# Kernel optimization log

Hardware: AMD Instinct MI355X
Metric: run time of the kernel (lower is better)

The kernel has to match this reference:

```python
"""Hybrid bidirectional encoder block: parallel retention + short gated convolution branches.

One layer: h = RMSNorm(x). A single combined input projection of h yields the
columns for both mixers (retention q/k/v and SiLU gate; short-conv B, C, x and
SiLU gate) plus two per-channel merge-gate logits of width D_MODEL.
  Branch A: bidirectional multi-scale retention (RetNet) in chunkwise-recurrent
            form, rotary on q/k, learned per-head decay per direction, forward
            scan (inclusive of the diagonal) + backward scan (strict), summed,
            per-head RMS group norm, times SiLU gate.
  Branch B: y = B * conv3_centred(C * x_in), depthwise width-3, times SiLU gate.
Each branch is projected to D_MODEL, merged with sigmoid gates, then one output
projection; residual add. Final RMSNorm.
Input x: (BATCH, SEQ, D_MODEL) float32. Output: (BATCH, SEQ, D_MODEL).
"""
import jax, jax.numpy as jnp
from jax import lax
import numpy as np

D_MODEL = 2048
BATCH = 2
SEQ = 16384
DEPTH = 1

RET_HEADS = 8
RET_QK_DIM = 128
RET_V_DIM = 128
RET_QK_WIDTH = RET_HEADS * RET_QK_DIM
RET_WIDTH = RET_HEADS * RET_V_DIM
CONV_WIDTH = D_MODEL // 2
CONV_K = 3
CHUNK = 128
N_BRANCH = 2
ROPE_BASE = 10000.0
EPS = 1e-6
COL_SIZES = (RET_QK_WIDTH, RET_QK_WIDTH, RET_WIDTH, RET_WIDTH,
             CONV_WIDTH, CONV_WIDTH, CONV_WIDTH, CONV_WIDTH,
             N_BRANCH * D_MODEL)
COL_SPLITS = tuple(int(c) for c in np.cumsum(COL_SIZES)[:-1])
IN_COLS = int(sum(COL_SIZES))
BRANCH_WIDTH = RET_WIDTH


def rmsnorm(x, gain):
    xf = x.astype(jnp.float32)
    y = xf * lax.rsqrt(jnp.mean(xf * xf, axis=-1, keepdims=True) + EPS)
    return (y * gain.astype(jnp.float32)).astype(x.dtype)


def rotary(x):
    s, dh = x.shape[1], x.shape[-1]
    pos = jnp.arange(s, dtype=jnp.float32)
    inv_freq = ROPE_BASE ** (-jnp.arange(0, dh, 2, dtype=jnp.float32) / dh)
    ang = pos[:, None] * inv_freq[None, :]
    cos = jnp.cos(ang)[None, :, None, :]
    sin = jnp.sin(ang)[None, :, None, :]
    xf = x.astype(jnp.float32)
    x1, x2 = jnp.split(xf, 2, axis=-1)
    return jnp.concatenate([x1 * cos - x2 * sin, x2 * cos + x1 * sin], axis=-1)


def retention_dir(q, k, v, log_gamma, strict):
    """One-direction chunkwise retention: o_n = sum_{m<=n (or m<n)} gamma^(n-m) (q_n.k_m) v_m.
    q, k: (B, H, S, Dk); v: (B, H, S, Dv); log_gamma: (H,) float32."""
    b, h, s, dk = q.shape
    dv = v.shape[-1]
    n = s // CHUNK
    qc = q.reshape(b, h, n, CHUNK, dk)
    kc = k.reshape(b, h, n, CHUNK, dk)
    vc = v.reshape(b, h, n, CHUNK, dv)
    pos = jnp.arange(CHUNK, dtype=jnp.float32)
    diff = pos[:, None] - pos[None, :]
    mask = (diff > 0) if strict else (diff >= 0)
    lg = log_gamma[:, None, None]
    decay = jnp.where(mask[None], jnp.exp(jnp.where(mask, diff, 0.0)[None] * lg), 0.0)
    scores = jnp.einsum('bhncd,bhnld->bhncl', qc, kc) * decay[None, :, None]
    intra = jnp.einsum('bhncl,bhnle->bhnce', scores, vc)
    k_w = jnp.exp((CHUNK - pos)[None, :] * log_gamma[:, None])
    kv = jnp.einsum('bhncd,hc,bhnce->bhnde', kc, k_w, vc)
    chunk_decay = jnp.exp(CHUNK * log_gamma)[None, :, None, None]

    def step(state, kv_n):
        return chunk_decay * state + kv_n, state

    _, states = lax.scan(step, jnp.zeros((b, h, dk, dv), jnp.float32), jnp.moveaxis(kv, 2, 0))
    states = jnp.moveaxis(states, 0, 2)
    q_w = jnp.exp(pos[None, :] * log_gamma[:, None])
    cross = jnp.einsum('bhncd,hc,bhnde->bhnce', qc, q_w, states)
    return (intra + cross).reshape(b, h, s, dv)


def bidirectional_retention(q, k, v, logit_fwd, logit_bwd):
    lg_f = jax.nn.log_sigmoid(logit_fwd.astype(jnp.float32))
    lg_b = jax.nn.log_sigmoid(logit_bwd.astype(jnp.float32))
    fwd = retention_dir(q, k, v, lg_f, strict=False)
    flip = lambda t: jnp.flip(t, axis=2)
    bwd = flip(retention_dir(flip(q), flip(k), flip(v), lg_b, strict=True))
    return fwd + bwd


def short_conv_centred(u, w):
    rhs = w[:, None, :].astype(u.dtype)
    return lax.conv_general_dilated(
        u, rhs, window_strides=(1,), padding=[(CONV_K // 2, CONV_K // 2)],
        dimension_numbers=('NWC', 'WIO', 'NWC'), feature_group_count=u.shape[-1])


def setup_inputs(seed: int = 0) -> dict:
    key = jax.random.key(seed)
    ks = jax.random.split(key, 12)
    f32 = jnp.float32
    x = jax.random.normal(ks[0], (BATCH, SEQ, D_MODEL), f32)
    norm_gain = 1.0 + 0.02 * jax.random.normal(ks[1], (DEPTH, D_MODEL), f32)
    w_in = jax.random.normal(ks[2], (DEPTH, D_MODEL, IN_COLS), f32) * D_MODEL ** -0.5
    base_logit = jnp.log(2.0 ** (5.0 + jnp.arange(RET_HEADS, dtype=f32)) - 1.0)
    decay_logit_fwd = base_logit[None] + 0.1 * jax.random.normal(ks[3], (DEPTH, RET_HEADS), f32)
    decay_logit_bwd = base_logit[None] + 0.1 * jax.random.normal(ks[4], (DEPTH, RET_HEADS), f32)
    ret_gn_gain = 1.0 + 0.02 * jax.random.normal(ks[5], (DEPTH, RET_WIDTH), f32)
    conv_w = jax.random.normal(ks[6], (DEPTH, CONV_K, CONV_WIDTH), f32) * CONV_K ** -0.5
    w_branch = jax.random.normal(ks[7], (DEPTH, N_BRANCH, BRANCH_WIDTH, D_MODEL), f32) * BRANCH_WIDTH ** -0.5
    w_out = jax.random.normal(ks[8], (DEPTH, D_MODEL, D_MODEL), f32) * D_MODEL ** -0.5
    final_gain = 1.0 + 0.02 * jax.random.normal(ks[9], (D_MODEL,), f32)
    return {"x": x, "norm_gain": norm_gain, "w_in": w_in,
            "decay_logit_fwd": decay_logit_fwd, "decay_logit_bwd": decay_logit_bwd,
            "ret_gn_gain": ret_gn_gain, "conv_w": conv_w, "w_branch": w_branch,
            "w_out": w_out, "final_gain": final_gain}


def reference(x, norm_gain, w_in, decay_logit_fwd, decay_logit_bwd, ret_gn_gain,
              conv_w, w_branch, w_out, final_gain):
    b, s, _ = x.shape
    for layer in range(DEPTH):
        h = rmsnorm(x, norm_gain[layer])
        proj = jnp.einsum('bsd,df->bsf', h, w_in[layer])
        q, k, v, g_ret, c_b, c_c, c_x, g_conv, merge_logits = jnp.split(proj, COL_SPLITS, axis=-1)

        q = rotary(q.reshape(b, s, RET_HEADS, RET_QK_DIM))
        k = rotary(k.reshape(b, s, RET_HEADS, RET_QK_DIM)) * (RET_QK_DIM ** -0.5)
        v = v.reshape(b, s, RET_HEADS, RET_V_DIM).astype(jnp.float32)
        to_bhsd = lambda t: jnp.transpose(t, (0, 2, 1, 3))
        o = bidirectional_retention(to_bhsd(q), to_bhsd(k), to_bhsd(v),
                                    decay_logit_fwd[layer], decay_logit_bwd[layer])
        o = jnp.transpose(o, (0, 2, 1, 3))
        o = o * lax.rsqrt(jnp.mean(o * o, axis=-1, keepdims=True) + EPS)
        o = o.reshape(b, s, RET_WIDTH) * ret_gn_gain[layer].astype(jnp.float32)
        branch_ret = (o * jax.nn.silu(g_ret.astype(jnp.float32))).astype(x.dtype)

        conv = short_conv_centred(c_c * c_x, conv_w[layer])
        branch_conv = c_b * conv * jax.nn.silu(g_conv)

        branches = jnp.stack([branch_ret, branch_conv], axis=2)
        up = jnp.einsum('bsnf,nfd->bsnd', branches, w_branch[layer])
        gates = jax.nn.sigmoid(merge_logits.reshape(b, s, N_BRANCH, D_MODEL))
        merged = jnp.sum(gates * up, axis=2)
        out = jnp.einsum('bsd,de->bse', merged, w_out[layer])
        x = x + out.astype(x.dtype)
    return rmsnorm(x, final_gain)
```

## Files before the change

kernel.hip:

```cpp
#include <hip/hip_runtime.h>
#include <hip/hip_cooperative_groups.h>
#include <cstdio>
namespace cg = cooperative_groups;

#define LAS __attribute__((address_space(3)))
typedef unsigned short bf16_t;
typedef short bf16x8 __attribute__((ext_vector_type(8)));
typedef float f32x4 __attribute__((ext_vector_type(4)));
typedef unsigned u32x4 __attribute__((ext_vector_type(4)));
typedef unsigned u32x2 __attribute__((ext_vector_type(2)));

constexpr int T_TOK = 32768, DM = 2048, SEQ = 16384, NCOL = 12288;
constexpr size_t MiB = 1ull << 20;
constexpr size_t WS_H = 0, WS_KV = 0, WS_WIN = 128 * MiB, WS_WB = 176 * MiB, WS_WO = 184 * MiB, WS_COS = 192 * MiB, WS_SIN = 196 * MiB,
                 WS_Q = 200 * MiB, WS_K = 264 * MiB, WS_MERGED = 200 * MiB, WS_V = 328 * MiB, WS_SG = 392 * MiB, WS_UW = 456 * MiB, WS_ST = 456 * MiB,
                 WS_GATE = 584 * MiB, WS_BR = 840 * MiB, WS_SSQ = 968 * MiB, WS_LG = 972 * MiB, WS_END = 973 * MiB;
constexpr int LDS_BYTES = 147456;
constexpr int TS = 136;

struct Params {
    const float* x; const float* norm_gain; const float* w_in; const float* lg_f; const float* lg_b; const float* gn_gain;
    const float* conv_w; const float* w_branch; const float* w_out; const float* final_gain; float* out; unsigned char* ws;
};

typedef __bf16 bf16x2_t __attribute__((ext_vector_type(2)));
typedef float f32x2_t __attribute__((ext_vector_type(2)));
__device__ __forceinline__ unsigned cvt_pk_bf16(float lo, float hi) { f32x2_t v = {lo, hi}; bf16x2_t b = __builtin_convertvector(v, bf16x2_t); return __builtin_bit_cast(unsigned, b); }
__device__ __forceinline__ bf16_t f2bf(float f) { unsigned u = __float_as_uint(f); u += 0x7FFFu + ((u >> 16) & 1u); return (bf16_t)(u >> 16); }
__device__ __forceinline__ float bf_lo(unsigned w) { return __uint_as_float(w << 16); }
__device__ __forceinline__ float bf_hi(unsigned w) { return __uint_as_float(w & 0xffff0000u); }
__device__ __forceinline__ float sigmoidf_(float x) { return __builtin_amdgcn_rcpf(1.0f + __expf(-x)); }
__device__ __forceinline__ float log2_sigmoid(float x) { return -log1pf(expf(-x)) * 1.4426950408889634f; }

namespace pg8 {
constexpr int BM = 256, BK = 64, HALF = 128, HTB = HALF * BK * 2, STAGE_BYTES = 8 * HTB, NXCD = 8, WGM = 8;
__host__ __device__ __forceinline__ int lds_byte(int r, int c) { const int st = (r >> 4) * 2 + (c >> 5), rr = r & 15, cc = c & 31, ob = rr * 64 + cc * 2; return st * 1024 + (ob ^ (((ob >> 9) & 1) << 5)); }
__host__ __device__ __forceinline__ void stage_rc(int b, int& R, int& C) { const int st = b / 1024, sb = b % 1024, swz = sb ^ (((sb >> 9) & 1) << 5); R = (st >> 1) * 16 + swz / 64; C = (st & 1) * 32 + (swz % 64) / 2; }
__host__ __device__ __forceinline__ int perm32(int rho) { const int n = rho >> 4, i = rho & 15; return 8 * (i >> 2) + 4 * n + (i & 3); }

struct Unit { int pm, pn, z; };
struct Gemm { const bf16_t* A; const bf16_t* Bt; int M, N, K; size_t zA, zB; };

struct Order {
    int nM, nN, nwg, G, c, zsh;
    __device__ void init(int M, int N, int G_, int c_, int zsh_) { nM = M / BM; nN = N / BM; nwg = nM * nN; G = G_; c = c_; zsh = zsh_; }
    __device__ bool next(int i, Unit& u) const {
        const int ti = i >> zsh; u.z = i & ((1 << zsh) - 1);
        const long L = (long)ti * G + c; if (L >= nwg) return false;
        int wgid = (int)L; { const int q = nwg / NXCD, r = nwg % NXCD, xcd = wgid % NXCD, off = wgid / NXCD; wgid = (xcd < r ? xcd * (q + 1) : r * (q + 1) + (xcd - r) * q) + off; }
        const int nig = WGM * nN, gid = wgid / nig, fm = gid * WGM, gsz = (nM - fm) < WGM ? (nM - fm) : WGM;
        u.pm = fm + ((wgid % nig) % gsz); u.pn = (wgid % nig) / gsz; return true;
    }
};

template <class Epi>
__device__ __forceinline__ void gemm_phase(LAS unsigned char* lds, const Gemm g, const Order& S, const Epi& E) {
    const int tid = threadIdx.x, wid = __builtin_amdgcn_readfirstlane(tid >> 6), lane = tid & 63, wr = wid >> 2, wc = wid & 3, fr = lane & 15, fq = lane >> 4;
    const int K = g.K, nt = K / BK;
    unsigned voffA[2], voffB[2];
#pragma unroll
    for (int i = 0; i < 2; ++i) { int R, C; stage_rc(tid * 16 + i * 8192, R, C); const int Rb = Epi::PERM ? ((R & ~31) + perm32(R & 31)) : R;
        voffA[i] = (unsigned)(R * K + C) * 2u; voffB[i] = (unsigned)(Rb * K + C) * 2u; }
    const size_t kstep = (size_t)(BK * 2);
    const size_t hstep = (size_t)HALF * K * 2;
    const size_t tstep = 2 * hstep;
    const unsigned ldsw = (unsigned)wid * 1024u;
    const int aoff = lds_byte(wr * 64 + fr, fq * 8), boff = lds_byte(wc * 32 + fr, fq * 8);
#define PG8_SA(b, h) (((b) * 2 + (h)) * HTB)
#define PG8_SB(b, h) ((4 + (b) * 2 + (h)) * HTB)
#define PG8_STAGE(bufoff, gbase, voff) do { _Pragma("unroll") for (int _i = 0; _i < 2; ++_i) \
        __builtin_amdgcn_global_load_lds((const unsigned*)((const char*)(gbase) + (voff)[_i]), (LAS unsigned*)(lds + (bufoff) + ldsw + _i * 8192), 16, 0, 0); } while (0)
#define PG8_LDA(dst, b, h) do { _Pragma("unroll") for (int m = 0; m < 4; ++m) _Pragma("unroll") for (int k = 0; k < 2; ++k) dst[m][k] = *(const LAS bf16x8*)(lds + PG8_SA(b, h) + aoff + m * 2048 + k * 1024); } while (0)
#define PG8_LDB(dst, b, h) do { _Pragma("unroll") for (int n = 0; n < 2; ++n) _Pragma("unroll") for (int k = 0; k < 2; ++k) dst[n][k] = *(const LAS bf16x8*)(lds + PG8_SB(b, h) + boff + n * 2048 + k * 1024); } while (0)
#define PG8_MMA(ai, bj, At, Bt) do { __builtin_amdgcn_s_setprio(1); _Pragma("unroll") for (int m = 0; m < 4; ++m) _Pragma("unroll") for (int n = 0; n < 2; ++n) _Pragma("unroll") for (int k = 0; k < 2; ++k) \
        acc[ai][bj][m][n] = __builtin_amdgcn_mfma_f32_16x16x32_bf16(Bt[n][k], At[m][k], acc[ai][bj][m][n], 0, 0, 0); __builtin_amdgcn_s_setprio(0); } while (0)
#define PG8_WAIT_V(n) asm volatile("s_waitcnt vmcnt(" #n ")" ::: "memory")
#define PG8_WAIT_L(n) asm volatile("s_waitcnt lgkmcnt(" #n ")" ::: "memory")
#define PG8_BAR __builtin_amdgcn_s_barrier()
#define PG8_SCHED __builtin_amdgcn_sched_barrier(0)
    Unit cur, nxt; int ui = 0;
    if (!S.next(0, cur)) return;
    f32x4 acc[2][2][4][2];
#pragma unroll
    for (int a = 0; a < 2; ++a)
#pragma unroll
        for (int b = 0; b < 2; ++b)
#pragma unroll
            for (int m = 0; m < 4; ++m)
#pragma unroll
                for (int n = 0; n < 2; ++n) acc[a][b][m][n] = (f32x4){0.f, 0.f, 0.f, 0.f};
    bf16x8 At[4][2], B0[2][2], B1[2][2];
    const char* cA = (const char*)g.A + (size_t)cur.pm * tstep + (size_t)cur.z * g.zA; const char* cB = (const char*)g.Bt + (size_t)cur.pn * tstep + (size_t)cur.z * g.zB;
    PG8_STAGE(PG8_SB(0, 0), cB, voffB); PG8_STAGE(PG8_SA(0, 0), cA, voffA); PG8_STAGE(PG8_SB(0, 1), cB + hstep, voffB); PG8_STAGE(PG8_SA(0, 1), cA + hstep, voffA);
    if (wr == 1) PG8_BAR;
    PG8_WAIT_V(4); PG8_BAR;
    PG8_STAGE(PG8_SB(1, 0), cB + kstep, voffB); PG8_STAGE(PG8_SA(1, 0), cA + kstep, voffA); PG8_STAGE(PG8_SB(1, 1), cB + hstep + kstep, voffB);
    PG8_WAIT_V(6); PG8_BAR;
    for (;;) {
        const bool has_next = S.next(ui + 1, nxt);
        const char* nA = has_next ? (const char*)g.A + (size_t)nxt.pm * tstep + (size_t)nxt.z * g.zA : cA;
        const char* nB = has_next ? (const char*)g.Bt + (size_t)nxt.pn * tstep + (size_t)nxt.z * g.zB : cB;
        for (int t = 0; t < nt; t += 2) {
            const bool last = (t == nt - 2);
            const char* a1 = cA + (size_t)(t + 1) * kstep;
            const char* a2 = last ? nA : cA + (size_t)(t + 2) * kstep; const char* b2 = last ? nB : cB + (size_t)(t + 2) * kstep;
            const char* a3 = a2 + kstep; const char* b3 = b2 + kstep;
            PG8_LDB(B0, 0, 0); PG8_SCHED; PG8_LDA(At, 0, 0); PG8_STAGE(PG8_SA(1, 1), a1 + hstep, voffA);
            PG8_WAIT_L(8); PG8_BAR; PG8_WAIT_L(0); PG8_MMA(0, 0, At, B0); PG8_BAR; PG8_SCHED;
            PG8_LDB(B1, 0, 1); PG8_STAGE(PG8_SB(0, 0), b2, voffB);
            PG8_BAR; PG8_WAIT_L(0); PG8_MMA(0, 1, At, B1); PG8_BAR;
            PG8_LDA(At, 0, 1); PG8_STAGE(PG8_SA(0, 0), a2, voffA);
            PG8_BAR; PG8_WAIT_L(0); PG8_MMA(1, 0, At, B0); PG8_BAR; PG8_SCHED;
            PG8_STAGE(PG8_SB(0, 1), b2 + hstep, voffB);
            PG8_WAIT_V(6); PG8_BAR; PG8_MMA(1, 1, At, B1); PG8_BAR;
            PG8_LDB(B0, 1, 0); PG8_SCHED; PG8_LDA(At, 1, 0); PG8_STAGE(PG8_SA(0, 1), a2 + hstep, voffA);
            PG8_WAIT_L(8); PG8_BAR; PG8_WAIT_L(0); PG8_MMA(0, 0, At, B0); PG8_BAR; PG8_SCHED;
            PG8_LDB(B1, 1, 1); PG8_STAGE(PG8_SB(1, 0), b3, voffB);
            PG8_BAR; PG8_WAIT_L(0); PG8_MMA(0, 1, At, B1); PG8_BAR;
            PG8_LDA(At, 1, 1); PG8_STAGE(PG8_SA(1, 0), a3, voffA);
            PG8_BAR; PG8_WAIT_L(0); PG8_MMA(1, 0, At, B0); PG8_BAR; PG8_SCHED;
            PG8_STAGE(PG8_SB(1, 1), b3 + hstep, voffB);
            PG8_WAIT_V(6); PG8_BAR; PG8_MMA(1, 1, At, B1); PG8_BAR;
        }
        E(acc, cur, wr, wc, fr, fq);
        if (!has_next) break;
#pragma unroll
        for (int a = 0; a < 2; ++a)
#pragma unroll
            for (int b = 0; b < 2; ++b)
#pragma unroll
                for (int m = 0; m < 4; ++m)
#pragma unroll
                    for (int n = 0; n < 2; ++n) acc[a][b][m][n] = (f32x4){0.f, 0.f, 0.f, 0.f};
        cur = nxt; cA = nA; cB = nB; ++ui;
    }
    PG8_WAIT_V(0);
    if (wr == 0) PG8_BAR;
    PG8_BAR;
#undef PG8_SA
#undef PG8_SB
#undef PG8_STAGE
#undef PG8_LDA
#undef PG8_LDB
#undef PG8_MMA
#undef PG8_WAIT_V
#undef PG8_WAIT_L
#undef PG8_BAR
#undef PG8_SCHED
}
}

struct Epi1 {
    static constexpr bool PERM = true;
    bf16_t *Q, *K, *V, *SG, *UW, *GATE; const float *COS, *SIN;
    __device__ __forceinline__ void operator()(const f32x4 (&acc)[2][2][4][2], const pg8::Unit& u, int wr, int wc, int fr, int fq) const {
        const int row0 = u.pm * 256 + wr * 64 + fr, lc = wc * 32 + 8 * fq, pn = u.pn;
        if (pn < 8) {
            bf16_t* base = (pn < 4 ? Q : K) + (pn & 3) * 256 + lc;
            const int i0 = lc >> 1;
#pragma unroll
            for (int ai = 0; ai < 2; ++ai) {
                f32x4 cs[4], sn[4];
#pragma unroll
                for (int m = 0; m < 4; ++m) { const int pos = (row0 + ai * 128 + m * 16) & (SEQ - 1);
                    cs[m] = *(const f32x4*)(COS + pos * 64 + i0); sn[m] = *(const f32x4*)(SIN + pos * 64 + i0); }
#pragma unroll
                for (int m = 0; m < 4; ++m) {
                    const int row = row0 + ai * 128 + m * 16;
#pragma unroll
                    for (int bj = 0; bj < 2; ++bj) {
                        const f32x4 v0 = acc[ai][bj][m][0], v1 = acc[ai][bj][m][1]; u32x4 w;
                        w.x = cvt_pk_bf16(v0[0] * cs[m][0] - v0[1] * sn[m][0], v0[1] * cs[m][0] + v0[0] * sn[m][0]);
                        w.y = cvt_pk_bf16(v0[2] * cs[m][1] - v0[3] * sn[m][1], v0[3] * cs[m][1] + v0[2] * sn[m][1]);
                        w.z = cvt_pk_bf16(v1[0] * cs[m][2] - v1[1] * sn[m][2], v1[1] * cs[m][2] + v1[0] * sn[m][2]);
                        w.w = cvt_pk_bf16(v1[2] * cs[m][3] - v1[3] * sn[m][3], v1[3] * cs[m][3] + v1[2] * sn[m][3]);
                        *(u32x4*)(base + (size_t)row * 1024 + bj * 128) = w; }
                }
            }
        } else if (pn < 16) {
            const bool act = pn >= 12;
            bf16_t* base = (act ? SG : V) + (pn & 3) * 256 + lc;
#pragma unroll
            for (int ai = 0; ai < 2; ++ai)
#pragma unroll
                for (int m = 0; m < 4; ++m) {
                    const int row = row0 + ai * 128 + m * 16;
#pragma unroll
                    for (int bj = 0; bj < 2; ++bj) {
                        f32x4 v0 = acc[ai][bj][m][0], v1 = acc[ai][bj][m][1];
                        if (act) {
#pragma unroll
                            for (int j = 0; j < 4; ++j) { v0[j] = v0[j] * sigmoidf_(v0[j]); v1[j] = v1[j] * sigmoidf_(v1[j]); } }
                        u32x4 w; w.x = cvt_pk_bf16(v0[0], v0[1]); w.y = cvt_pk_bf16(v0[2], v0[3]); w.z = cvt_pk_bf16(v1[0], v1[1]); w.w = cvt_pk_bf16(v1[2], v1[3]);
                        *(u32x4*)(base + (size_t)row * 1024 + bj * 128) = w; }
                }
        } else if (pn < 32) {
            const int ch0 = 64 * (pn - 16) + 16 * wc + 4 * fq;
#pragma unroll
            for (int ai = 0; ai < 2; ++ai)
#pragma unroll
                for (int m = 0; m < 4; ++m) {
                    const int row = row0 + ai * 128 + m * 16;
                    const f32x4 cc = acc[ai][0][m][0], cx = acc[ai][0][m][1], cb = acc[ai][1][m][0], g = acc[ai][1][m][1];
                    u32x4 w;
                    w.x = cvt_pk_bf16(cc[0] * cx[0], cb[0] * g[0] * sigmoidf_(g[0]));
                    w.y = cvt_pk_bf16(cc[1] * cx[1], cb[1] * g[1] * sigmoidf_(g[1]));
                    w.z = cvt_pk_bf16(cc[2] * cx[2], cb[2] * g[2] * sigmoidf_(g[2]));
                    w.w = cvt_pk_bf16(cc[3] * cx[3], cb[3] * g[3] * sigmoidf_(g[3]));
                    *(u32x4*)(UW + ((size_t)row * 1024 + ch0) * 2) = w;
                }
        } else {
            bf16_t* base = GATE + (pn - 32) * 256 + lc;
#pragma unroll
            for (int ai = 0; ai < 2; ++ai)
#pragma unroll
                for (int m = 0; m < 4; ++m) {
                    const int row = row0 + ai * 128 + m * 16;
#pragma unroll
                    for (int bj = 0; bj < 2; ++bj) {
                        const f32x4 v0 = acc[ai][bj][m][0], v1 = acc[ai][bj][m][1];
                        u32x4 w; w.x = cvt_pk_bf16(sigmoidf_(v0[0]), sigmoidf_(v0[1])); w.y = cvt_pk_bf16(sigmoidf_(v0[2]), sigmoidf_(v0[3]));
                        w.z = cvt_pk_bf16(sigmoidf_(v1[0]), sigmoidf_(v1[1])); w.w = cvt_pk_bf16(sigmoidf_(v1[2]), sigmoidf_(v1[3]));
                        *(u32x4*)(base + (size_t)row * 4096 + bj * 128) = w; }
                }
        }
    }
};

struct Epi2 {
    static constexpr bool PERM = true;
    const bf16_t* GATE; bf16_t* MERGED;
    __device__ __forceinline__ void operator()(const f32x4 (&acc)[2][2][4][2], const pg8::Unit& u, int wr, int wc, int fr, int fq) const {
        const int row0 = u.pm * 256 + wr * 64 + fr, col = u.pn * 256 + wc * 32 + 8 * fq;
#pragma unroll
        for (int ai = 0; ai < 2; ++ai) {
            u32x4 gw[4][2], pw[4][2];
#pragma unroll
            for (int m = 0; m < 4; ++m)
#pragma unroll
                for (int bj = 0; bj < 2; ++bj) { const int row = row0 + ai * 128 + m * 16;
                    gw[m][bj] = *(const u32x4*)(GATE + (size_t)row * 4096 + u.z * 2048 + col + bj * 128);
                    pw[m][bj] = u.z ? *(const u32x4*)(MERGED + (size_t)row * 2048 + col + bj * 128) : (u32x4){0u, 0u, 0u, 0u}; }
#pragma unroll
            for (int m = 0; m < 4; ++m)
#pragma unroll
                for (int bj = 0; bj < 2; ++bj) { const int row = row0 + ai * 128 + m * 16;
                    const u32x4 g = gw[m][bj], pv = pw[m][bj]; const f32x4 v0 = acc[ai][bj][m][0], v1 = acc[ai][bj][m][1];
                    u32x4 w;
                    w.x = cvt_pk_bf16(bf_lo(g.x) * v0[0] + bf_lo(pv.x), bf_hi(g.x) * v0[1] + bf_hi(pv.x));
                    w.y = cvt_pk_bf16(bf_lo(g.y) * v0[2] + bf_lo(pv.y), bf_hi(g.y) * v0[3] + bf_hi(pv.y));
                    w.z = cvt_pk_bf16(bf_lo(g.z) * v1[0] + bf_lo(pv.z), bf_hi(g.z) * v1[1] + bf_hi(pv.z));
                    w.w = cvt_pk_bf16(bf_lo(g.w) * v1[2] + bf_lo(pv.w), bf_hi(g.w) * v1[3] + bf_hi(pv.w));
                    *(u32x4*)(MERGED + (size_t)row * 2048 + col + bj * 128) = w; }
        }
    }
};

struct Epi3 {
    static constexpr bool PERM = false;
    const float* X; float* OUT; float* SSQ;
    __device__ __forceinline__ void operator()(const f32x4 (&acc)[2][2][4][2], const pg8::Unit& u, int wr, int wc, int fr, int fq) const {
        const int row0 = u.pm * 256 + wr * 64 + fr, col0 = u.pn * 256 + wc * 32 + 4 * fq;
#pragma unroll
        for (int ai = 0; ai < 2; ++ai) {
            f32x4 xv[4][2][2];
#pragma unroll
            for (int m = 0; m < 4; ++m)
#pragma unroll
                for (int bj = 0; bj < 2; ++bj)
#pragma unroll
                    for (int n = 0; n < 2; ++n) xv[m][bj][n] = *(const f32x4*)(X + (size_t)(row0 + ai * 128 + m * 16) * 2048 + col0 + bj * 128 + n * 16);
#pragma unroll
            for (int m = 0; m < 4; ++m) {
                const int row = row0 + ai * 128 + m * 16; const size_t off = (size_t)row * 2048 + col0; float ss = 0.f;
#pragma unroll
                for (int bj = 0; bj < 2; ++bj)
#pragma unroll
                    for (int n = 0; n < 2; ++n) { const f32x4 y = xv[m][bj][n] + acc[ai][bj][m][n];
                        *(f32x4*)(OUT + off + bj * 128 + n * 16) = y; ss += (y[0] * y[0] + y[1] * y[1]) + (y[2] * y[2] + y[3] * y[3]); }
                ss += __shfl_xor(ss, 16); ss += __shfl_xor(ss, 32);
                if (fq == 0) SSQ[(size_t)row * 32 + u.pn * 4 + wc] = ss;
            }
        }
    }
};

__device__ __forceinline__ int win_src_col(int c, float& scale) {
    scale = 1.0f;
    if (c < 2048) { const int p = c & 127; if (c >= 1024) scale = 0.08838834764831845f; return (c & ~127) + (p >> 1) + 64 * (p & 1); }
    if (c < 4096 || c >= 8192) return c;
    const int l = (c - 4096) & 255, ct = (c - 4096) >> 8, bj = l >> 7, rem = l & 127, wc = rem >> 5, fq = (rem & 31) >> 3, j8 = rem & 7;
    const int ch = 64 * ct + 16 * wc + 4 * fq + (j8 & 3);
    const int qty = bj == 0 ? (j8 < 4 ? 1 : 2) : (j8 < 4 ? 0 : 3);
    return 4096 + qty * 1024 + ch;
}

__device__ void phase_prologue(const Params& p, LAS unsigned char* lds) {
    const int tid = threadIdx.x, G = gridDim.x;
    unsigned char* ws = p.ws;
    if (blockIdx.x == 0 && tid < 16) ((float*)(ws + WS_LG))[tid] = log2_sigmoid(tid < 8 ? p.lg_f[tid] : p.lg_b[tid - 8]);
    LAS float* tile = (LAS float*)lds;
    for (int tix = blockIdx.x; tix < 8192; tix += G) {
        const float* src; bf16_t* dst; int ld, Kd, n0, k0; bool isin = false;
        if (tix < 6144) { src = p.w_in; dst = (bf16_t*)(ws + WS_WIN); ld = NCOL; Kd = 2048; n0 = (tix >> 5) * 64; k0 = (tix & 31) * 64; isin = true; }
        else if (tix < 7168) { const int t = tix - 6144, z = t >> 9, tt = t & 511; src = p.w_branch + (size_t)z * 1024 * 2048; dst = (bf16_t*)(ws + WS_WB) + (size_t)z * 2048 * 1024; ld = 2048; Kd = 1024; n0 = (tt >> 4) * 64; k0 = (tt & 15) * 64; }
        else { const int t = tix - 7168; src = p.w_out; dst = (bf16_t*)(ws + WS_WO); ld = 2048; Kd = 2048; n0 = (t >> 5) * 64; k0 = (t & 31) * 64; }
        __syncthreads();
        { const int nn = tid & 63, kk0 = tid >> 6; float sc = 1.0f; const int scol = isin ? win_src_col(n0 + nn, sc) : (n0 + nn);
#pragma unroll
          for (int it = 0; it < 8; ++it) { const int kk = kk0 + 8 * it; tile[kk * 65 + nn] = src[(size_t)(k0 + kk) * ld + scol] * sc; } }
        __syncthreads();
        { const int nn = tid >> 3, kq = tid & 7; float v[8];
#pragma unroll
          for (int j = 0; j < 8; ++j) v[j] = tile[(kq * 8 + j) * 65 + nn];
          u32x4 w; w.x = cvt_pk_bf16(v[0], v[1]); w.y = cvt_pk_bf16(v[2], v[3]); w.z = cvt_pk_bf16(v[4], v[5]); w.w = cvt_pk_bf16(v[6], v[7]);
          *(u32x4*)(dst + (size_t)(n0 + nn) * Kd + k0 + kq * 8) = w; }
    }
    {
        float* COS = (float*)(ws + WS_COS); float* SIN = (float*)(ws + WS_SIN);
        for (int idx = blockIdx.x * 512 + tid; idx < SEQ * 64; idx += G * 512) {
            const int pos = idx >> 6, i = idx & 63;
            const float invf = (float)exp2(-(double)i * (13.287712379549449 / 64.0));
            const float angf = (float)pos * invf;
            const double a = (double)angf;
            const double n = rint(a * 0.15915494309189535);
            double r = fma(-n, 6.283185307179586, a); r = fma(-n, 2.4492935982947064e-16, r);
            const double qd = rint(r * 0.6366197723675814); const int q = (int)qd;
            double y = fma(-qd, 1.5707963267948966, r); y = fma(-qd, 6.123233995736766e-17, y);
            const double y2 = y * y;
            double sp = -2.5052108385441720e-08; sp = fma(sp, y2, 2.7557319223985893e-06); sp = fma(sp, y2, -1.9841269841269841e-04); sp = fma(sp, y2, 8.3333333333333332e-03); sp = fma(sp, y2, -1.6666666666666666e-01);
            const double sy = fma(y * y2, sp, y);
            double cp = 2.0876756987868099e-09; cp = fma(cp, y2, -2.7557319223985888e-07); cp = fma(cp, y2, 2.4801587301587302e-05); cp = fma(cp, y2, -1.3888888888888889e-03); cp = fma(cp, y2, 4.1666666666666664e-02); cp = fma(cp, y2, -0.5);
            const double cy = fma(y2, cp, 1.0);
            double s, c;
            switch (q & 3) { case 0: s = sy; c = cy; break; case 1: s = cy; c = -sy; break; case 2: s = -sy; c = -cy; break; default: s = -cy; c = sy; break; }
            COS[idx] = (float)c; SIN[idx] = (float)s;
        }
    }
    {
        bf16_t* H = (bf16_t*)(ws + WS_H); const int lane = tid & 63, wv = tid >> 6;
        f32x4 gn[8];
#pragma unroll
        for (int i = 0; i < 8; ++i) gn[i] = *(const f32x4*)(p.norm_gain + i * 256 + lane * 4);
        for (int row = (blockIdx.x * 8 + wv) * 2; row < T_TOK; row += G * 16) {
            f32x4 v[2][8]; float ss[2] = {0.f, 0.f};
#pragma unroll
            for (int r = 0; r < 2; ++r)
#pragma unroll
                for (int i = 0; i < 8; ++i) v[r][i] = *(const f32x4*)(p.x + (size_t)(row + r) * DM + i * 256 + lane * 4);
#pragma unroll
            for (int r = 0; r < 2; ++r) {
#pragma unroll
                for (int i = 0; i < 8; ++i) ss[r] += (v[r][i][0] * v[r][i][0] + v[r][i][1] * v[r][i][1]) + (v[r][i][2] * v[r][i][2] + v[r][i][3] * v[r][i][3]);
#pragma unroll
                for (int o = 32; o >= 1; o >>= 1) ss[r] += __shfl_xor(ss[r], o);
                const float rstd = rsqrtf(ss[r] * (1.0f / 2048.0f) + 1e-6f);
#pragma unroll
                for (int i = 0; i < 8; ++i) {
                    u32x2 w; w.x = cvt_pk_bf16(v[r][i][0] * rstd * gn[i][0], v[r][i][1] * rstd * gn[i][1]); w.y = cvt_pk_bf16(v[r][i][2] * rstd * gn[i][2], v[r][i][3] * rstd * gn[i][3]);
                    *(u32x2*)(H + (size_t)(row + r) * DM + i * 256 + lane * 4) = w; }
            }
        }
    }
}

__device__ __forceinline__ void mm128(f32x4 (&acc)[4][2], const LAS bf16_t* At, const LAS bf16_t* Bt, int wr, int wc, int fr, int fq) {
    __builtin_amdgcn_sched_barrier(0);
#pragma unroll 1
    for (int kb = 0; kb < 4; ++kb) {
        bf16x8 a[4], b[2];
#pragma unroll
        for (int m = 0; m < 4; ++m) a[m] = *(const LAS bf16x8*)(At + (64 * wr + 16 * m + fr) * TS + kb * 32 + fq * 8);
#pragma unroll
        for (int n = 0; n < 2; ++n) b[n] = *(const LAS bf16x8*)(Bt + (32 * wc + 16 * n + fr) * TS + kb * 32 + fq * 8);
#pragma unroll
        for (int m = 0; m < 4; ++m)
#pragma unroll
            for (int n = 0; n < 2; ++n) acc[m][n] = __builtin_amdgcn_mfma_f32_16x16x32_bf16(b[n], a[m], acc[m][n], 0, 0, 0);
    }
}
__device__ __forceinline__ void zero_acc(f32x4 (&acc)[4][2]) {
#pragma unroll
    for (int m = 0; m < 4; ++m)
#pragma unroll
        for (int n = 0; n < 2; ++n) acc[m][n] = (f32x4){0.f, 0.f, 0.f, 0.f};
}
__device__ __forceinline__ void stage_nat(LAS bf16_t* dst, const bf16_t* src, size_t ld, int tid) {
#pragma unroll
    for (int it = 0; it < 4; ++it) { const int idx = tid + 512 * it, row = idx >> 4, cg8 = idx & 15;
        const u32x4 v = *(const u32x4*)(src + (size_t)row * ld + cg8 * 8); *(LAS u32x4*)(dst + row * TS + cg8 * 8) = v; }
}

__device__ void phase_r1(const Params& p, LAS unsigned char* lds) {
    const int tid = threadIdx.x, wid = __builtin_amdgcn_readfirstlane(tid >> 6), lane = tid & 63, wr = wid >> 2, wc = wid & 3, fr = lane & 15, fq = lane >> 4;
    LAS bf16_t* VT = (LAS bf16_t*)lds; LAS bf16_t* KfT = VT + 128 * TS; LAS bf16_t* KbT = KfT + 128 * TS;
    const bf16_t* Kg = (const bf16_t*)(p.ws + WS_K); const bf16_t* Vg = (const bf16_t*)(p.ws + WS_V); bf16_t* KV = (bf16_t*)(p.ws + WS_KV);
    for (int unit = blockIdx.x; unit < 2048; unit += gridDim.x) {
        const int bh = unit >> 7, n = unit & 127, b = bh >> 3, h = bh & 7;
        const float lgf = ((const float*)(p.ws + WS_LG))[h], lgb = ((const float*)(p.ws + WS_LG))[8 + h];
        const size_t rowbase = (size_t)b * SEQ + (size_t)n * 128;
        __syncthreads();
        { const int s = tid & 127, eg0 = tid >> 7;
          const float wf = exp2f((float)(128 - s) * lgf), wb = exp2f((float)(s + 1) * lgb);
#pragma unroll
          for (int it = 0; it < 4; ++it) { const int eg = eg0 + 4 * it;
              const u32x4 kw = *(const u32x4*)(Kg + (rowbase + s) * 1024 + h * 128 + eg * 8);
              const u32x4 vw = *(const u32x4*)(Vg + (rowbase + s) * 1024 + h * 128 + eg * 8);
              const unsigned kk[4] = {kw.x, kw.y, kw.z, kw.w}, vv[4] = {vw.x, vw.y, vw.z, vw.w};
#pragma unroll
              for (int j = 0; j < 4; ++j) { const float k0 = bf_lo(kk[j]), k1 = bf_hi(kk[j]); const int r0 = (eg * 8 + 2 * j) * TS + s, r1 = r0 + TS;
                  KfT[r0] = f2bf(k0 * wf); KfT[r1] = f2bf(k1 * wf); KbT[r0] = f2bf(k0 * wb); KbT[r1] = f2bf(k1 * wb);
                  VT[r0] = (bf16_t)(vv[j] & 0xffffu); VT[r1] = (bf16_t)(vv[j] >> 16); } } }
        __syncthreads();
#pragma unroll
        for (int dir = 0; dir < 2; ++dir) {
            f32x4 acc[4][2]; zero_acc(acc);
            mm128(acc, VT, dir ? KbT : KfT, wr, wc, fr, fq);
            bf16_t* dst = KV + ((size_t)((dir * 16 + bh) * 128 + n)) * 16384;
#pragma unroll
            for (int m = 0; m < 4; ++m)
#pragma unroll
                for (int nn = 0; nn < 2; ++nn) { const int e = 64 * wr + 16 * m + fr, d = 32 * wc + 16 * nn + 4 * fq;
                    u32x2 w; w.x = cvt_pk_bf16(acc[m][nn][0], acc[m][nn][1]); w.y = cvt_pk_bf16(acc[m][nn][2], acc[m][nn][3]);
                    *(u32x2*)(dst + e * 128 + d) = w; }
        }
    }
}

__device__ void phase_conv(const Params& p) {
    const int tid = threadIdx.x; const int cg4 = tid & 255, half = tid >> 8;
    const unsigned* UW = (const unsigned*)(p.ws + WS_UW); bf16_t* BR1 = (bf16_t*)(p.ws + WS_BR) + (size_t)T_TOK * 1024;
    const f32x4 k0 = *(const f32x4*)(p.conv_w + cg4 * 4), k1 = *(const f32x4*)(p.conv_w + 1024 + cg4 * 4), k2 = *(const f32x4*)(p.conv_w + 2048 + cg4 * 4);
    for (int unit = blockIdx.x; unit < 512; unit += gridDim.x) {
        const int tb = unit * 64 + half * 32;
        for (int bt = 0; bt < 4; ++bt) {
            const int t0 = tb + bt * 8;
            u32x4 r[10];
#pragma unroll
            for (int j = 0; j < 10; ++j) {
                const bool valid = !((j == 0 && (t0 & (SEQ - 1)) == 0) || (j == 9 && ((t0 + 8) & (SEQ - 1)) == 0));
                r[j] = valid ? *(const u32x4*)(UW + (size_t)(t0 - 1 + j) * 1024 + cg4 * 4) : (u32x4){0u, 0u, 0u, 0u}; }
#pragma unroll
            for (int i = 0; i < 8; ++i) {
                const u32x4 prev = r[i], cur = r[i + 1], nxt = r[i + 2];
                const float c0 = k0[0] * bf_lo(prev.x) + k1[0] * bf_lo(cur.x) + k2[0] * bf_lo(nxt.x);
                const float c1 = k0[1] * bf_lo(prev.y) + k1[1] * bf_lo(cur.y) + k2[1] * bf_lo(nxt.y);
                const float c2 = k0[2] * bf_lo(prev.z) + k1[2] * bf_lo(cur.z) + k2[2] * bf_lo(nxt.z);
                const float c3 = k0[3] * bf_lo(prev.w) + k1[3] * bf_lo(cur.w) + k2[3] * bf_lo(nxt.w);
                u32x2 w; w.x = cvt_pk_bf16(c0 * bf_hi(cur.x), c1 * bf_hi(cur.y)); w.y = cvt_pk_bf16(c2 * bf_hi(cur.z), c3 * bf_hi(cur.w));
                *(u32x2*)(BR1 + (size_t)(t0 + i) * 1024 + cg4 * 4) = w;
            }
        }
    }
}

__device__ void phase_scan(const Params& p) {
    const int tid = threadIdx.x;
    const bf16_t* KV = (const bf16_t*)(p.ws + WS_KV); bf16_t* ST = (bf16_t*)(p.ws + WS_ST);
    for (int item = blockIdx.x * 512 + tid; item < 131072; item += gridDim.x * 512) {
        const int q = item & 4095, bh = (item >> 12) & 15, dir = item >> 16, h = bh & 7;
        const float lg = ((const float*)(p.ws + WS_LG))[dir * 8 + h];
        const float a = exp2f(128.0f * lg);
        const size_t base = (size_t)((dir * 16 + bh) * 128) * 16384 + (size_t)q * 4;
        float s0 = 0.f, s1 = 0.f, s2 = 0.f, s3 = 0.f;
        for (int step = 0; step < 128; step += 8) {
            u32x2 kv[8];
#pragma unroll
            for (int j = 0; j < 8; ++j) { const int n = dir ? 127 - (step + j) : (step + j); kv[j] = *(const u32x2*)(KV + base + (size_t)n * 16384); }
#pragma unroll
            for (int j = 0; j < 8; ++j) { const int n = dir ? 127 - (step + j) : (step + j);
                u32x2 w; w.x = cvt_pk_bf16(s0, s1); w.y = cvt_pk_bf16(s2, s3); *(u32x2*)(ST + base + (size_t)n * 16384) = w;
                s0 = a * s0 + bf_lo(kv[j].x); s1 = a * s1 + bf_hi(kv[j].x); s2 = a * s2 + bf_lo(kv[j].y); s3 = a * s3 + bf_hi(kv[j].y); }
        }
    }
}

__device__ __forceinline__ void ld_nat(u32x4 (&r)[4], const bf16_t* src, size_t ld, int tid) {
#pragma unroll
    for (int it = 0; it < 4; ++it) { const int idx = tid + 512 * it, row = idx >> 4, cg8 = idx & 15; r[it] = *(const u32x4*)(src + (size_t)row * ld + cg8 * 8); }
}
__device__ __forceinline__ void st_nat(LAS bf16_t* dst, const u32x4 (&r)[4], int tid) {
#pragma unroll
    for (int it = 0; it < 4; ++it) { const int idx = tid + 512 * it, row = idx >> 4, cg8 = idx & 15; *(LAS u32x4*)(dst + row * TS + cg8 * 8) = r[it]; }
}
__device__ __forceinline__ void ld_tr(u32x4 (&r)[4], const bf16_t* src, int tid) {
    const int s = tid & 127, eg0 = tid >> 7;
#pragma unroll
    for (int it = 0; it < 4; ++it) r[it] = *(const u32x4*)(src + (size_t)s * 1024 + (eg0 + 4 * it) * 8);
}
__device__ __forceinline__ void st_tr(LAS bf16_t* dst, const u32x4 (&r)[4], int tid) {
    const int s = tid & 127, eg0 = tid >> 7;
#pragma unroll
    for (int it = 0; it < 4; ++it) { const int eg = eg0 + 4 * it; const unsigned vv[4] = {r[it].x, r[it].y, r[it].z, r[it].w};
#pragma unroll
        for (int j = 0; j < 4; ++j) { const int r0 = (eg * 8 + 2 * j) * TS + s; dst[r0] = (bf16_t)(vv[j] & 0xffffu); dst[r0 + TS] = (bf16_t)(vv[j] >> 16); } }
}

__device__ void phase_r3(const Params& p, LAS unsigned char* lds) {
    const int tid = threadIdx.x, wid = __builtin_amdgcn_readfirstlane(tid >> 6), lane = tid & 63, wr = wid >> 2, wc = wid & 3, fr = lane & 15, fq = lane >> 4;
    LAS bf16_t* Qs = (LAS bf16_t*)lds; LAS bf16_t* Ks = Qs + 128 * TS; LAS bf16_t* VT = Ks + 128 * TS; LAS bf16_t* Ss = VT + 128 * TS; LAS float* red = (LAS float*)(Ss + 128 * TS);
    const bf16_t* Qg = (const bf16_t*)(p.ws + WS_Q); const bf16_t* Kg = (const bf16_t*)(p.ws + WS_K); const bf16_t* Vg = (const bf16_t*)(p.ws + WS_V);
    const bf16_t* SG = (const bf16_t*)(p.ws + WS_SG); const bf16_t* ST = (const bf16_t*)(p.ws + WS_ST); bf16_t* BR0 = (bf16_t*)(p.ws + WS_BR);
    const int G = gridDim.x;
    u32x4 rq[4], rk[4];
    { const int unit = blockIdx.x;
      if (unit < 2048) { const int bh = unit >> 7, n = unit & 127, b = bh >> 3, h = bh & 7; const size_t rowbase = (size_t)b * SEQ + (size_t)n * 128;
        ld_nat(rq, Qg + rowbase * 1024 + h * 128, 1024, tid); ld_nat(rk, Kg + rowbase * 1024 + h * 128, 1024, tid); } }
    for (int unit = blockIdx.x; unit < 2048; unit += G) {
        const int bh = unit >> 7, n = unit & 127, b = bh >> 3, h = bh & 7;
        const float lgf = ((const float*)(p.ws + WS_LG))[h], lgb = ((const float*)(p.ws + WS_LG))[8 + h];
        const size_t rowbase = (size_t)b * SEQ + (size_t)n * 128;
        u32x4 rv[4], rs[4], rb[4];
        ld_tr(rv, Vg + rowbase * 1024 + h * 128, tid); ld_nat(rs, ST + ((size_t)((0 * 16 + bh) * 128 + n)) * 16384, 128, tid);
        ld_nat(rb, ST + ((size_t)((1 * 16 + bh) * 128 + n)) * 16384, 128, tid);
        u32x2 sg[4][2];
#pragma unroll
        for (int nn = 0; nn < 2; ++nn) { const int e0 = 32 * wc + 16 * nn + 4 * fq;
#pragma unroll
            for (int m = 0; m < 4; ++m) sg[m][nn] = *(const u32x2*)(SG + (rowbase + 64 * wr + 16 * m + fr) * 1024 + h * 128 + e0); }
        __builtin_amdgcn_sched_barrier(0);
        __syncthreads();
        st_nat(Qs, rq, tid); st_nat(Ks, rk, tid); st_nat(Ss, rs, tid); st_tr(VT, rv, tid);
        __builtin_amdgcn_sched_barrier(0);
        __syncthreads();
        f32x4 accP[4][2], acc1[4][2], acc2[4][2];
        zero_acc(accP); mm128(accP, Qs, Ks, wr, wc, fr, fq);
        float rowf[4], rowb[4], colf[2][4], colb[2][4];
#pragma unroll
        for (int m = 0; m < 4; ++m) { const float tf = (float)(64 * wr + 16 * m + fr); rowf[m] = __builtin_amdgcn_exp2f(tf * lgf); rowb[m] = __builtin_amdgcn_exp2f(-tf * lgb); }
#pragma unroll
        for (int nn = 0; nn < 2; ++nn)
#pragma unroll
            for (int j = 0; j < 4; ++j) { const float sf = (float)(32 * wc + 16 * nn + 4 * fq + j); colf[nn][j] = __builtin_amdgcn_exp2f(-sf * lgf); colb[nn][j] = __builtin_amdgcn_exp2f(sf * lgb); }
#pragma unroll
        for (int m = 0; m < 4; ++m)
#pragma unroll
            for (int nn = 0; nn < 2; ++nn)
#pragma unroll
                for (int j = 0; j < 4; ++j) { const int t = 64 * wr + 16 * m + fr, s = 32 * wc + 16 * nn + 4 * fq + j;
                    accP[m][nn][j] *= (s <= t) ? rowf[m] * colf[nn][j] : rowb[m] * colb[nn][j]; }
        zero_acc(acc1); mm128(acc1, Qs, Ss, wr, wc, fr, fq);
#pragma unroll
        for (int m = 0; m < 4; ++m)
#pragma unroll
            for (int nn = 0; nn < 2; ++nn) acc1[m][nn] *= rowf[m];
        __syncthreads();
#pragma unroll
        for (int m = 0; m < 4; ++m)
#pragma unroll
            for (int nn = 0; nn < 2; ++nn) { const int t = 64 * wr + 16 * m + fr, s = 32 * wc + 16 * nn + 4 * fq;
                u32x2 w; w.x = cvt_pk_bf16(accP[m][nn][0], accP[m][nn][1]); w.y = cvt_pk_bf16(accP[m][nn][2], accP[m][nn][3]);
                *(LAS u32x2*)(Ks + t * TS + s) = w; }
        st_nat(Ss, rb, tid);
        __builtin_amdgcn_sched_barrier(0);
        { const int nu = unit + G;
          if (nu < 2048) { const int bh2 = nu >> 7, n2 = nu & 127, b2 = bh2 >> 3, h2 = bh2 & 7; const size_t rowbase2 = (size_t)b2 * SEQ + (size_t)n2 * 128;
            ld_nat(rq, Qg + rowbase2 * 1024 + h2 * 128, 1024, tid); ld_nat(rk, Kg + rowbase2 * 1024 + h2 * 128, 1024, tid); } }
        __builtin_amdgcn_sched_barrier(0);
        __syncthreads();
        zero_acc(acc2); mm128(acc2, Qs, Ss, wr, wc, fr, fq);
        { const float g127 = __builtin_amdgcn_exp2f(127.0f * lgb);
#pragma unroll
          for (int m = 0; m < 4; ++m) { const float sc = g127 * rowb[m];
#pragma unroll
            for (int nn = 0; nn < 2; ++nn) acc1[m][nn] += acc2[m][nn] * sc; } }
        mm128(acc1, Ks, VT, wr, wc, fr, fq);
#pragma unroll
        for (int m = 0; m < 4; ++m) { float ss = 0.f;
#pragma unroll
            for (int nn = 0; nn < 2; ++nn) ss += (acc1[m][nn][0] * acc1[m][nn][0] + acc1[m][nn][1] * acc1[m][nn][1]) + (acc1[m][nn][2] * acc1[m][nn][2] + acc1[m][nn][3] * acc1[m][nn][3]);
            ss += __shfl_xor(ss, 16); ss += __shfl_xor(ss, 32);
            if (fq == 0) red[(64 * wr + 16 * m + fr) * 4 + wc] = ss; }
        __syncthreads();
#pragma unroll
        for (int m = 0; m < 4; ++m) { const int t = 64 * wr + 16 * m + fr; const f32x4 r4 = *(const LAS f32x4*)(red + t * 4);
            const float rstd = __builtin_amdgcn_rsqf(((r4[0] + r4[1]) + (r4[2] + r4[3])) * (1.0f / 128.0f) + 1e-6f);
#pragma unroll
            for (int nn = 0; nn < 2; ++nn) { const int e0 = 32 * wc + 16 * nn + 4 * fq; const f32x4 gg = *(const f32x4*)(p.gn_gain + h * 128 + e0);
                u32x2 w; w.x = cvt_pk_bf16(acc1[m][nn][0] * rstd * gg[0] * bf_lo(sg[m][nn].x), acc1[m][nn][1] * rstd * gg[1] * bf_hi(sg[m][nn].x));
                w.y = cvt_pk_bf16(acc1[m][nn][2] * rstd * gg[2] * bf_lo(sg[m][nn].y), acc1[m][nn][3] * rstd * gg[3] * bf_hi(sg[m][nn].y));
                *(u32x2*)(BR0 + (rowbase + t) * 1024 + h * 128 + e0) = w; } }
    }
}

__device__ void phase_final(const Params& p) {
    const int tid = threadIdx.x, lane = tid & 63, wv = tid >> 6; const float* SSQ = (const float*)(p.ws + WS_SSQ);
    f32x4 g[8];
#pragma unroll
    for (int i = 0; i < 8; ++i) g[i] = *(const f32x4*)(p.final_gain + i * 256 + lane * 4);
    for (int row = (blockIdx.x * 8 + wv) * 2; row < T_TOK; row += gridDim.x * 16) {
        float ss[2]; f32x4 y[2][8];
#pragma unroll
        for (int r = 0; r < 2; ++r) { ss[r] = lane < 32 ? SSQ[(size_t)(row + r) * 32 + lane] : 0.f;
#pragma unroll
            for (int i = 0; i < 8; ++i) y[r][i] = *(const f32x4*)(p.out + (size_t)(row + r) * DM + i * 256 + lane * 4); }
#pragma unroll
        for (int r = 0; r < 2; ++r) {
#pragma unroll
            for (int o = 32; o >= 1; o >>= 1) ss[r] += __shfl_xor(ss[r], o);
            const float rstd = rsqrtf(ss[r] * (1.0f / 2048.0f) + 1e-6f);
#pragma unroll
            for (int i = 0; i < 8; ++i) *(f32x4*)(p.out + (size_t)(row + r) * DM + i * 256 + lane * 4) = y[r][i] * rstd * g[i]; }
    }
}

__device__ __forceinline__ void grid_barrier(cg::grid_group& grid) {
    asm volatile("s_waitcnt vmcnt(0) lgkmcnt(0)" ::: "memory");
    grid.sync();
    __builtin_amdgcn_fence(__ATOMIC_ACQUIRE, "agent");
    asm volatile("s_waitcnt vmcnt(0)" ::: "memory");
}

__global__ void __launch_bounds__(512, 2) fwd_megakernel(Params p) {
    extern __shared__ __attribute__((aligned(16))) unsigned char lds_raw[];
    LAS unsigned char* lds = (LAS unsigned char*)lds_raw;
    cg::grid_group grid = cg::this_grid();
    unsigned char* ws = p.ws;
    const int G = gridDim.x, c = blockIdx.x;

#ifndef PHM
#define PHM 255
#endif
    if (PHM & 1) phase_prologue(p, lds);
    grid_barrier(grid);
    if (PHM & 2) {
        pg8::Gemm g{(const bf16_t*)(ws + WS_H), (const bf16_t*)(ws + WS_WIN), T_TOK, NCOL, 2048, 0, 0};
        pg8::Order S; S.init(T_TOK, NCOL, G, c, 0);
        Epi1 E{(bf16_t*)(ws + WS_Q), (bf16_t*)(ws + WS_K), (bf16_t*)(ws + WS_V), (bf16_t*)(ws + WS_SG), (bf16_t*)(ws + WS_UW), (bf16_t*)(ws + WS_GATE), (const float*)(ws + WS_COS), (const float*)(ws + WS_SIN)};
        pg8::gemm_phase<Epi1>(lds, g, S, E);
    }
    grid_barrier(grid);
    if (PHM & 4) phase_r1(p, lds);
    if (PHM & 4) phase_conv(p);
    grid_barrier(grid);
    if (PHM & 8) phase_scan(p);
    grid_barrier(grid);
    if (PHM & 16) phase_r3(p, lds);
    grid_barrier(grid);
    if (PHM & 32) {
        pg8::Gemm g{(const bf16_t*)(ws + WS_BR), (const bf16_t*)(ws + WS_WB), T_TOK, 2048, 1024, (size_t)T_TOK * 1024 * 2, (size_t)2048 * 1024 * 2};
        pg8::Order S; S.init(T_TOK, 2048, G, c, 1);
        Epi2 E{(const bf16_t*)(ws + WS_GATE), (bf16_t*)(ws + WS_MERGED)};
        pg8::gemm_phase<Epi2>(lds, g, S, E);
    }
    grid_barrier(grid);
    if (PHM & 64) {
        pg8::Gemm g{(const bf16_t*)(ws + WS_MERGED), (const bf16_t*)(ws + WS_WO), T_TOK, 2048, 2048, 0, 0};
        pg8::Order S; S.init(T_TOK, 2048, G, c, 0);
        Epi3 E{p.x, p.out, (float*)(ws + WS_SSQ)};
        pg8::gemm_phase<Epi3>(lds, g, S, E);
    }
    grid_barrier(grid);
    if (PHM & 128) phase_final(p);
}

extern "C" void kernel_launch(void* const* d_in, const int* in_sizes, int n_in, void* d_out, int out_size, void* d_ws, size_t ws_size, hipStream_t stream) {
    static int grid_blocks = 0;
    if (!grid_blocks) {
        if (n_in != 10 || out_size != T_TOK * DM || ws_size < WS_END) { fprintf(stderr, "kernel_launch: unexpected shapes (n_in %d out %d ws %zu)\n", n_in, out_size, ws_size); grid_blocks = -1; return; }
        int dev = 0, cus = 0, per_cu = 0;
        hipGetDevice(&dev);
        hipDeviceGetAttribute(&cus, hipDeviceAttributeMultiprocessorCount, dev);
        if (hipFuncSetAttribute((const void*)fwd_megakernel, hipFuncAttributeMaxDynamicSharedMemorySize, LDS_BYTES) != hipSuccess) { fprintf(stderr, "kernel_launch: hipFuncSetAttribute failed\n"); grid_blocks = -1; return; }
        hipOccupancyMaxActiveBlocksPerMultiprocessor(&per_cu, (const void*)fwd_megakernel, 512, LDS_BYTES);
        if (per_cu < 1) { fprintf(stderr, "kernel_launch: occupancy query says %d blocks per CU\n", per_cu); per_cu = 1; }
        grid_blocks = cus * per_cu;
    }
    if (grid_blocks < 0) return;
    Params p{};
    p.x = (const float*)d_in[0]; p.norm_gain = (const float*)d_in[1]; p.w_in = (const float*)d_in[2]; p.lg_f = (const float*)d_in[3]; p.lg_b = (const float*)d_in[4];
    p.gn_gain = (const float*)d_in[5]; p.conv_w = (const float*)d_in[6]; p.w_branch = (const float*)d_in[7]; p.w_out = (const float*)d_in[8]; p.final_gain = (const float*)d_in[9];
    p.out = (float*)d_out; p.ws = (unsigned char*)d_ws;
    void* args[] = {&p};
    hipError_t e = hipLaunchCooperativeKernel((const void*)fwd_megakernel, dim3(grid_blocks), dim3(512), args, LDS_BYTES, stream);
    if (e != hipSuccess) fprintf(stderr, "cooperative launch failed: %s (grid %d)\n", hipGetErrorString(e), grid_blocks);
}
```

Measured before the change: 2.704 ms.

## Replace cooperative grid syncs with hierarchical per-XCD atomic barrier

Six of the seven cooperative-groups grid.sync calls become a custom two-level barrier. Blocks first count arrivals per XCD, then one leader per XCD arrives at a top-level counter, with generation words to release waiters. Spin loops use s_sleep and give up after a timeout. The aim is to cut contention and latency on the single global barrier counter across chiplets. In exchange it adds a memset launch before every call, relies on reading the XCC id from a hardware register, and the timeout escape could silently break ordering.

```diff
diff --git a/kernel.hip b/kernel.hip
--- a/kernel.hip
+++ b/kernel.hip
@@ -14,7 +14,7 @@
 constexpr size_t MiB = 1ull << 20;
 constexpr size_t WS_H = 0, WS_KV = 0, WS_WIN = 128 * MiB, WS_WB = 176 * MiB, WS_WO = 184 * MiB, WS_COS = 192 * MiB, WS_SIN = 196 * MiB,
                  WS_Q = 200 * MiB, WS_K = 264 * MiB, WS_MERGED = 200 * MiB, WS_V = 328 * MiB, WS_SG = 392 * MiB, WS_UW = 456 * MiB, WS_ST = 456 * MiB,
-                 WS_GATE = 584 * MiB, WS_BR = 840 * MiB, WS_SSQ = 968 * MiB, WS_LG = 972 * MiB, WS_END = 973 * MiB;
+                 WS_GATE = 584 * MiB, WS_BR = 840 * MiB, WS_SSQ = 968 * MiB, WS_LG = 972 * MiB, WS_BAR = 972 * MiB + 65536, WS_END = 973 * MiB;
 constexpr int LDS_BYTES = 147456;
 constexpr int TS = 136;
 
@@ -604,6 +604,68 @@
     }
 }
 
+
+#define XB_TMO      128
+#define XB_XCNT(j)  (256  + 64 * (j))
+#define XB_XSUB(j)  (1280 + 64 * (j))
+#define XB_XGEN(j)  (2304 + 64 * (j))
+#define XB_TOP      3328
+#define XB_TOPGEN   3392
+#define XCD_BAR_WORDS 3456
+#define XB_SPIN_CAP (1u << 18)
+__device__ __forceinline__ unsigned xb_ld(unsigned* p)              { return __hip_atomic_load(p, __ATOMIC_RELAXED, __HIP_MEMORY_SCOPE_AGENT); }
+__device__ __forceinline__ unsigned xb_add(unsigned* p, unsigned v) { return __hip_atomic_fetch_add(p, v, __ATOMIC_RELAXED, __HIP_MEMORY_SCOPE_AGENT); }
+__device__ __forceinline__ unsigned xb_xcc_id() { return (unsigned)__builtin_amdgcn_s_getreg((3 << 11) | 20) & 0xFu; }
+#define XB_SPIN(cond, bar) do { unsigned _sp = 0; while (cond) { __builtin_amdgcn_s_sleep(1); \
+    if ((++_sp & 255u) == 0u) { if (xb_ld(&(bar)[XB_TMO])) break; if (_sp > XB_SPIN_CAP) { atomicAdd(&(bar)[XB_TMO], 1u); break; } } } } while (0)
+struct XcdBarrier { unsigned* bar; unsigned x; volatile LAS unsigned* st; };
+__device__ __forceinline__ XcdBarrier xcd_barrier_post(unsigned* bar, volatile LAS unsigned* st) {
+    XcdBarrier b; b.bar = bar; b.x = xb_xcc_id(); b.st = st;
+    if (threadIdx.x == 0) (void)xb_add(&bar[XB_XCNT(b.x)], 1u);
+    return b;
+}
+__device__ __forceinline__ void xcd_barrier_complete(unsigned* bar, unsigned x, unsigned& nloc, unsigned& nx) {
+    const unsigned G = gridDim.x * gridDim.y * gridDim.z;
+    unsigned sum, cnt, mine, sp = 0u;
+    for (;;) {
+        sum = 0u; cnt = 0u; mine = 0u;
+#pragma unroll
+        for (unsigned j = 0; j < 16; ++j) { const unsigned c = xb_ld(&bar[XB_XCNT(j)]); sum += c; cnt += (c > 0u) ? 1u : 0u; mine = (j == x) ? c : mine; }
+        if (sum == G) break;
+        __builtin_amdgcn_s_sleep(1);
+        if ((++sp & 255u) == 0u) { if (xb_ld(&bar[XB_TMO])) break; if (sp > XB_SPIN_CAP) { atomicAdd(&bar[XB_TMO], 1u); break; } }
+    }
+    nloc = mine > 0u ? mine : 1u; nx = cnt > 0u ? cnt : 1u;
+}
+__device__ __forceinline__ void xcd_barrier(const XcdBarrier& b) {
+    asm volatile("s_waitcnt vmcnt(0)" ::: "memory");
+    __syncthreads();
+    if (threadIdx.x == 0) {
+        unsigned* bar = b.bar;
+        __builtin_amdgcn_s_waitcnt(0);
+        unsigned nloc = b.st[0], nx = b.st[1];
+        if (nloc == 0u) { xcd_barrier_complete(bar, b.x, nloc, nx); b.st[0] = nloc; b.st[1] = nx; }
+        const unsigned old = xb_add(&bar[XB_XSUB(b.x)], 1u);
+        const unsigned gen = old / nloc;
+        if (old + 1u == (gen + 1u) * nloc) {
+            __builtin_amdgcn_fence(__ATOMIC_RELEASE, "agent");
+            asm volatile("s_waitcnt vmcnt(0)" ::: "memory");
+            const unsigned og = xb_add(&bar[XB_TOP], 1u);
+            const unsigned tg = og / nx;
+            if (og + 1u == (tg + 1u) * nx) xb_add(&bar[XB_TOPGEN], 1u);
+            else XB_SPIN(xb_ld(&bar[XB_TOPGEN]) == tg, bar);
+            __builtin_amdgcn_fence(__ATOMIC_ACQUIRE, "agent");
+            xb_add(&bar[XB_XGEN(b.x)], 1u);
+            asm volatile("s_waitcnt vmcnt(0)" ::: "memory");
+        } else {
+            XB_SPIN(xb_ld(&bar[XB_XGEN(b.x)]) == gen, bar);
+            __builtin_amdgcn_fence(__ATOMIC_ACQUIRE, "agent");
+            asm volatile("s_waitcnt vmcnt(0)" ::: "memory");
+        }
+    }
+    __syncthreads();
+}
+
 __device__ __forceinline__ void grid_barrier(cg::grid_group& grid) {
     asm volatile("s_waitcnt vmcnt(0) lgkmcnt(0)" ::: "memory");
     grid.sync();
@@ -617,6 +679,10 @@
     cg::grid_group grid = cg::this_grid();
     unsigned char* ws = p.ws;
     const int G = gridDim.x, c = blockIdx.x;
+    volatile LAS unsigned* xst = (volatile LAS unsigned*)(lds + LDS_BYTES - 16);
+    if (threadIdx.x < 2) xst[threadIdx.x] = 0u;
+    __syncthreads();
+    const XcdBarrier xbar = xcd_barrier_post((unsigned*)(ws + WS_BAR), xst);
 
 #ifndef PHM
 #define PHM 255
@@ -629,28 +695,28 @@
         Epi1 E{(bf16_t*)(ws + WS_Q), (bf16_t*)(ws + WS_K), (bf16_t*)(ws + WS_V), (bf16_t*)(ws + WS_SG), (bf16_t*)(ws + WS_UW), (bf16_t*)(ws + WS_GATE), (const float*)(ws + WS_COS), (const float*)(ws + WS_SIN)};
         pg8::gemm_phase<Epi1>(lds, g, S, E);
     }
-    grid_barrier(grid);
+    xcd_barrier(xbar);
     if (PHM & 4) phase_r1(p, lds);
     if (PHM & 4) phase_conv(p);
-    grid_barrier(grid);
+    xcd_barrier(xbar);
     if (PHM & 8) phase_scan(p);
-    grid_barrier(grid);
+    xcd_barrier(xbar);
     if (PHM & 16) phase_r3(p, lds);
-    grid_barrier(grid);
+    xcd_barrier(xbar);
     if (PHM & 32) {
         pg8::Gemm g{(const bf16_t*)(ws + WS_BR), (const bf16_t*)(ws + WS_WB), T_TOK, 2048, 1024, (size_t)T_TOK * 1024 * 2, (size_t)2048 * 1024 * 2};
         pg8::Order S; S.init(T_TOK, 2048, G, c, 1);
         Epi2 E{(const bf16_t*)(ws + WS_GATE), (bf16_t*)(ws + WS_MERGED)};
         pg8::gemm_phase<Epi2>(lds, g, S, E);
     }
-    grid_barrier(grid);
+    xcd_barrier(xbar);
     if (PHM & 64) {
         pg8::Gemm g{(const bf16_t*)(ws + WS_MERGED), (const bf16_t*)(ws + WS_WO), T_TOK, 2048, 2048, 0, 0};
         pg8::Order S; S.init(T_TOK, 2048, G, c, 0);
         Epi3 E{p.x, p.out, (float*)(ws + WS_SSQ)};
         pg8::gemm_phase<Epi3>(lds, g, S, E);
     }
-    grid_barrier(grid);
+    xcd_barrier(xbar);
     if (PHM & 128) phase_final(p);
 }
 
@@ -671,6 +737,7 @@
     p.x = (const float*)d_in[0]; p.norm_gain = (const float*)d_in[1]; p.w_in = (const float*)d_in[2]; p.lg_f = (const float*)d_in[3]; p.lg_b = (const float*)d_in[4];
     p.gn_gain = (const float*)d_in[5]; p.conv_w = (const float*)d_in[6]; p.w_branch = (const float*)d_in[7]; p.w_out = (const float*)d_in[8]; p.final_gain = (const float*)d_in[9];
     p.out = (float*)d_out; p.ws = (unsigned char*)d_ws;
+    if (hipMemsetAsync((char*)d_ws + WS_BAR, 0, XCD_BAR_WORDS * 4, stream) != hipSuccess) { fprintf(stderr, "kernel_launch: memset of barrier words failed\n"); return; }
     void* args[] = {&p};
     hipError_t e = hipLaunchCooperativeKernel((const void*)fwd_megakernel, dim3(grid_blocks), dim3(512), args, LDS_BYTES, stream);
     if (e != hipSuccess) fprintf(stderr, "cooperative launch failed: %s (grid %d)\n", hipGetErrorString(e), grid_blocks);
```

Result: faster. 2.465 ms (-8.9%).
